# Kernel tuning notes

Measured on AMD Instinct MI355X. Metric: run time of the kernel, lower is better.

The kernel has to match this reference:

```python
"""Hybrid residual block for a chunk-causal streaming encoder (Hymba-style parallel head groups).

Each layer: h = RMSNorm(x); one combined input projection produces, for two parallel head groups,
  - multi-scale pooling mixer (PoolFormer style): value path (POOL_WIDTH) + SiLU gate path (POOL_WIDTH)
  - chunked attention with clipped relative-position bias (U2 / streaming Conformer style):
    q, k, v (ATTN_WIDTH each) + SiLU gate path (ATTN_WIDTH)
Branch outputs are gated, concatenated over head groups, passed through one output projection
and added to the residual stream. A final RMSNorm is applied after the stack.

Inputs:  x (BATCH, SEQ, D_MODEL) float32 plus per-layer parameters (leading DEPTH axis).
Output:  (BATCH, SEQ, D_MODEL).
"""
import math
import jax, jax.numpy as jnp
from jax import lax

D_MODEL = 1024
BATCH = 8
SEQ = 8192
DEPTH = 1

CHUNK = 64
MIX_WIDTH = D_MODEL
POOL_WIDTH = MIX_WIDTH // 2
ATTN_WIDTH = MIX_WIDTH - POOL_WIDTH
POOL_WINDOWS = (2, 4, 8, 16)
N_POOL_GROUPS = len(POOL_WINDOWS)
POOL_GROUP_DIM = POOL_WIDTH // N_POOL_GROUPS
HEAD_DIM = 64
N_HEADS = ATTN_WIDTH // HEAD_DIM
LEFT_CHUNKS = 8
BAND = (LEFT_CHUNKS + 1) * CHUNK
MAX_REL = 64
N_REL = 2 * MAX_REL + 1
IN_PROJ_WIDTH = 2 * POOL_WIDTH + 4 * ATTN_WIDTH
EPS = 1e-6
MASK_VALUE = -1e30


def rms_norm(x, g):
    xf = x.astype(jnp.float32)
    y = xf * lax.rsqrt(jnp.mean(xf * xf, axis=-1, keepdims=True) + EPS)
    return (y * g.astype(jnp.float32)).astype(x.dtype)


def multiscale_pool(v, pool_w, pool_scale):
    """Causal multi-scale pooling mixer. v: (B, S, POOL_WIDTH) -> (B, S, POOL_WIDTH)."""
    S = v.shape[1]
    vf = v.astype(jnp.float32)
    cs = jnp.pad(jnp.cumsum(vf, axis=1), ((0, 0), (1, 0), (0, 0)))
    t = jnp.arange(S)
    diffs = []
    for gi, w in enumerate(POOL_WINDOWS):
        sl = slice(gi * POOL_GROUP_DIM, (gi + 1) * POOL_GROUP_DIM)
        cs_g = cs[..., sl]
        lo = jnp.maximum(t + 1 - w, 0)
        win_sum = cs_g[:, 1:] - jnp.take(cs_g, lo, axis=1)
        count = (t + 1 - lo).astype(jnp.float32)[None, :, None]
        diffs.append(win_sum / count - vf[..., sl])
    d = jnp.stack(diffs, axis=2)
    y = jnp.einsum('bsgc,gcd->bsgd', d, pool_w.astype(jnp.float32))
    y = y.reshape(y.shape[0], S, POOL_WIDTH) * pool_scale.astype(jnp.float32)
    return y.astype(v.dtype)


def chunked_rel_attention(q, k, v, rel_bias):
    """Chunk-causal banded attention. q,k,v: (B, S, H, Dh); each chunk reads itself + LEFT_CHUNKS previous chunks."""
    B, S, H, Dh = q.shape
    n_chunks = S // CHUNK
    pad = LEFT_CHUNKS * CHUNK
    kp = jnp.pad(k, ((0, 0), (pad, 0), (0, 0), (0, 0)))
    vp = jnp.pad(v, ((0, 0), (pad, 0), (0, 0), (0, 0)))
    qc = jnp.moveaxis(q.reshape(B, n_chunks, CHUNK, H, Dh), 1, 0)
    i = jnp.arange(CHUNK)
    j = jnp.arange(BAND)
    rel = j[None, :] - pad - i[:, None]
    rel_idx = jnp.clip(rel, -MAX_REL, MAX_REL) + MAX_REL
    bias = rel_bias.astype(jnp.float32)[:, rel_idx]
    scale = 1.0 / math.sqrt(Dh)

    def one_chunk(args):
        c, qb = args
        start = c * CHUNK
        kb = lax.dynamic_slice_in_dim(kp, start, BAND, axis=1)
        vb = lax.dynamic_slice_in_dim(vp, start, BAND, axis=1)
        s = jnp.einsum('bqhd,bkhd->bhqk', qb, kb).astype(jnp.float32) * scale + bias[None]
        valid = (start + j - pad) >= 0
        s = jnp.where(valid[None, None, None, :], s, MASK_VALUE)
        p = jax.nn.softmax(s, axis=-1)
        return jnp.einsum('bhqk,bkhd->bqhd', p.astype(vb.dtype), vb)

    out = lax.map(one_chunk, (jnp.arange(n_chunks), qc))
    return jnp.moveaxis(out, 0, 1).reshape(B, S, H * Dh)


def setup_inputs(seed: int = 0) -> dict:
    key = jax.random.key(seed)
    ks = jax.random.split(key, 9)
    x = jax.random.normal(ks[0], (BATCH, SEQ, D_MODEL), jnp.float32)
    norm_gain = 1.0 + 0.02 * jax.random.normal(ks[1], (DEPTH, D_MODEL), jnp.float32)
    w_in = jax.random.normal(ks[2], (DEPTH, D_MODEL, IN_PROJ_WIDTH), jnp.float32) * D_MODEL ** -0.5
    pool_w = jax.random.normal(ks[3], (DEPTH, N_POOL_GROUPS, POOL_GROUP_DIM, POOL_GROUP_DIM), jnp.float32) * POOL_GROUP_DIM ** -0.5
    pool_scale = 1.0 + 0.02 * jax.random.normal(ks[4], (DEPTH, POOL_WIDTH), jnp.float32)
    rel_bias = 0.5 * jax.random.normal(ks[5], (DEPTH, N_HEADS, N_REL), jnp.float32)
    w_out = jax.random.normal(ks[6], (DEPTH, MIX_WIDTH, D_MODEL), jnp.float32) * MIX_WIDTH ** -0.5
    final_norm_gain = 1.0 + 0.02 * jax.random.normal(ks[7], (D_MODEL,), jnp.float32)
    return {"x": x, "norm_gain": norm_gain, "w_in": w_in, "pool_w": pool_w,
            "pool_scale": pool_scale, "rel_bias": rel_bias, "w_out": w_out,
            "final_norm_gain": final_norm_gain}


def reference(x, norm_gain, w_in, pool_w, pool_scale, rel_bias, w_out, final_norm_gain):
    B, S, _ = x.shape
    for layer in range(DEPTH):
        h = rms_norm(x, norm_gain[layer])
        proj = jnp.einsum('bsd,de->bse', h, w_in[layer])
        o = 0
        pool_v = proj[..., o:o + POOL_WIDTH]; o += POOL_WIDTH
        pool_g = proj[..., o:o + POOL_WIDTH]; o += POOL_WIDTH
        q = proj[..., o:o + ATTN_WIDTH]; o += ATTN_WIDTH
        k = proj[..., o:o + ATTN_WIDTH]; o += ATTN_WIDTH
        v = proj[..., o:o + ATTN_WIDTH]; o += ATTN_WIDTH
        attn_g = proj[..., o:o + ATTN_WIDTH]
        y_pool = multiscale_pool(pool_v, pool_w[layer], pool_scale[layer]) * jax.nn.silu(pool_g)
        qh = q.reshape(B, S, N_HEADS, HEAD_DIM)
        kh = k.reshape(B, S, N_HEADS, HEAD_DIM)
        vh = v.reshape(B, S, N_HEADS, HEAD_DIM)
        y_attn = chunked_rel_attention(qh, kh, vh, rel_bias[layer]) * jax.nn.silu(attn_g)
        y = jnp.concatenate([y_pool, y_attn], axis=-1)
        x = x + jnp.einsum('bse,ed->bsd', y, w_out[layer])
    return rms_norm(x, final_norm_gain)
```

## Files before the change

### kernel.hip

```cpp
#include <hip/hip_runtime.h>
#include <hip/hip_cooperative_groups.h>
#include <cstdio>
#include <cstdint>
__device__ __forceinline__ float xsum32(float v) { auto rr = __builtin_amdgcn_permlane32_swap(__builtin_bit_cast(unsigned, v), __builtin_bit_cast(unsigned, v), false, false); return __builtin_bit_cast(float, (unsigned)rr[0]) + __builtin_bit_cast(float, (unsigned)rr[1]); }
__device__ __forceinline__ float xmax32(float v) { auto rr = __builtin_amdgcn_permlane32_swap(__builtin_bit_cast(unsigned, v), __builtin_bit_cast(unsigned, v), false, false); return fmaxf(__builtin_bit_cast(float, (unsigned)rr[0]), __builtin_bit_cast(float, (unsigned)rr[1])); }
__device__ __forceinline__ float xsum16(float v) { auto rr = __builtin_amdgcn_permlane16_swap(__builtin_bit_cast(unsigned, v), __builtin_bit_cast(unsigned, v), false, false); return __builtin_bit_cast(float, (unsigned)rr[0]) + __builtin_bit_cast(float, (unsigned)rr[1]); }
namespace pg8 {
#define PG8_LAS __attribute__((address_space(3)))
typedef unsigned short bf16_t;
typedef short bf16x8 __attribute__((ext_vector_type(8)));
typedef float f32x4 __attribute__((ext_vector_type(4)));
typedef unsigned u32x4 __attribute__((ext_vector_type(4)));
constexpr int BM = 256, BK = 64, HALF = 128, HTB = HALF * BK * 2  , STAGE_BYTES = 8 * HTB, NXCD = 8, WGM = 8;

__host__ __device__ __forceinline__ int lds_byte(int r, int c) { const int st = (r >> 4) * 2 + (c >> 5), rr = r & 15, cc = c & 31, ob = rr * 64 + cc * 2; return st * 1024 + (ob ^ (((ob >> 9) & 1) << 5)); }
__host__ __device__ __forceinline__ void stage_rc(int b, int& R, int& C) { const int st = b / 1024, sb = b % 1024, swz = sb ^ (((sb >> 9) & 1) << 5); R = (st >> 1) * 16 + swz / 64; C = (st & 1) * 32 + (swz % 64) / 2; }
__host__ __device__ __forceinline__ int perm32(int rho) { const int n = rho >> 4, i = rho & 15; return 8 * (i >> 2) + 4 * n + (i & 3); }

struct Unit { int pm, pn; };
struct Gemm { const bf16_t* A; const bf16_t* Bt; int M, N, K; };

struct StaticOrder {
    int nM, nN, nwg, G, c;
    __host__ __device__ void init(int M, int N, int G_, int c_) { nM = M / BM; nN = N / BM; nwg = nM * nN; G = G_; c = c_; }
    __host__ __device__ bool next(int i, Unit& u) const {
        const long L = (long)i * G + c; if (L >= nwg) return false;
        int wgid = (int)L; { const int q = nwg / NXCD, r = nwg % NXCD, xcd = wgid % NXCD, off = wgid / NXCD; wgid = (xcd < r ? xcd * (q + 1) : r * (q + 1) + (xcd - r) * q) + off; }
        const int nig = WGM * nN, gid = wgid / nig, fm = gid * WGM, gsz = (nM - fm) < WGM ? (nM - fm) : WGM;
        u.pm = fm + ((wgid % nig) % gsz); u.pn = (wgid % nig) / gsz; return true;
    }
    __device__ __forceinline__ void a_ready(const Unit&) const {}
    __device__ __forceinline__ void done(const Unit&) const {}
};

__device__ __forceinline__ unsigned cvt_pk_bf16(float lo, float hi) { unsigned r; asm volatile("v_cvt_pk_bf16_f32 %0, %1, %2" : "=v"(r) : "v"(lo), "v"(hi)); return r; }
__device__ __forceinline__ unsigned short bf16_1(float v) { return (unsigned short)(cvt_pk_bf16(v, v) & 0xffffu); }
struct EpiProj {
    static constexpr bool PERM = true, AFTER_DRAIN = false;
    bf16_t* P; bf16_t* KF; bf16_t* VF;
    __device__ __forceinline__ void operator()(const f32x4 (&acc)[2][2][4][2], const Unit& u, int wr, int wc, int fr, int fq) const {
        const int row0 = u.pm * BM + wr * 64 + fr, col0 = u.pn * BM + wc * 32 + 8 * fq;
        if (u.pn == 6 || u.pn == 7) {
            const int b = row0 >> 13, s0 = row0 & 8191;
#pragma unroll
            for (int ai = 0; ai < 2; ++ai)
#pragma unroll
                for (int m = 0; m < 4; ++m) { const int s = s0 + ai * HALF + m * 16;
#pragma unroll
                    for (int bj = 0; bj < 2; ++bj) { const int ck = col0 - 1536 + bj * HALF, h = ck >> 6, d0 = ck & 63;
                        const size_t idx = ((((((size_t)(b * 8 + h) * 256 + (s >> 5)) * 4 + (d0 >> 4)) * 2 + ((d0 >> 3) & 1)) * 32 + (s & 31))) * 8;
                        const f32x4 v0 = acc[ai][bj][m][0], v1 = acc[ai][bj][m][1];
                        u32x4 w; w.x = cvt_pk_bf16(v0[0], v0[1]); w.y = cvt_pk_bf16(v0[2], v0[3]); w.z = cvt_pk_bf16(v1[0], v1[1]); w.w = cvt_pk_bf16(v1[2], v1[3]);
                        *(u32x4*)(KF + idx) = w; } }
        } else if (u.pn == 8 || u.pn == 9) {
            const int b = row0 >> 13, s0 = row0 & 8191;
#pragma unroll
            for (int ai = 0; ai < 2; ++ai)
#pragma unroll
                for (int m = 0; m < 4; ++m) { const int s = s0 + ai * HALF + m * 16;
                    const int sj = ((s >> 3) & 1) * 4 + (s & 3), shi = (s >> 2) & 1, ss2 = (s >> 4) & 1, sblk = s >> 5;
#pragma unroll
                    for (int bj = 0; bj < 2; ++bj) { const int cv = col0 - 2048 + bj * HALF, h = cv >> 6, d0 = cv & 63;
                        bf16_t* base = VF + (((((((size_t)(b * 8 + h) * 256 + sblk) * 2 + ss2) * 2 + (d0 >> 5)) * 2 + shi) * 32 + (d0 & 31))) * 8 + sj;
#pragma unroll
                        for (int n = 0; n < 2; ++n)
#pragma unroll
                            for (int e = 0; e < 4; ++e) base[(4 * n + e) * 8] = bf16_1(acc[ai][bj][m][n][e]); } }
        } else {
#pragma unroll
            for (int ai = 0; ai < 2; ++ai)
#pragma unroll
                for (int m = 0; m < 4; ++m) { bf16_t* rowp = P + (size_t)(row0 + ai * HALF + m * 16) * 3072 + col0;
#pragma unroll
                    for (int bj = 0; bj < 2; ++bj) { const f32x4 v0 = acc[ai][bj][m][0], v1 = acc[ai][bj][m][1];
                        u32x4 w; w.x = cvt_pk_bf16(v0[0], v0[1]); w.y = cvt_pk_bf16(v0[2], v0[3]); w.z = cvt_pk_bf16(v1[0], v1[1]); w.w = cvt_pk_bf16(v1[2], v1[3]);
                        *(u32x4*)(rowp + bj * HALF) = w; } }
        }
    }
};
struct EpiOut {
    static constexpr bool PERM = false, AFTER_DRAIN = false;
    const float* X; float* O; unsigned long long* rowacc; const float* gain;
    __device__ __forceinline__ void operator()(f32x4 (&acc)[2][2][4][2], const Unit& u, int wr, int wc, int fr, int fq) const {
        const int row0 = u.pm * BM + wr * 64 + fr, col0 = u.pn * BM + wc * 32 + 4 * fq;
#pragma unroll
        for (int ai = 0; ai < 2; ++ai)
#pragma unroll
            for (int m = 0; m < 4; ++m) { const int row = row0 + ai * HALF + m * 16; const size_t off = (size_t)row * 1024 + col0; float ss = 0.f;
#pragma unroll
                for (int bj = 0; bj < 2; ++bj)
#pragma unroll
                    for (int n = 0; n < 2; ++n) { const f32x4 xv = *(const f32x4*)(X + off + bj * HALF + n * 16); const f32x4 o = xv + acc[ai][bj][m][n];
                        acc[ai][bj][m][n] = o; ss += (o[0] * o[0] + o[1] * o[1]) + (o[2] * o[2] + o[3] * o[3]); }
                ss = xsum16(ss); ss = xsum32(ss);
                if (fq == 0) { const unsigned long long q = (unsigned long long)(ss * 1048576.0f + 0.5f);
                    (void)__hip_atomic_fetch_add(rowacc + row, (q << 8) | 1ull, __ATOMIC_RELAXED, __HIP_MEMORY_SCOPE_AGENT); } }
        f32x4 gv[2][2];
#pragma unroll
        for (int bj = 0; bj < 2; ++bj)
#pragma unroll
            for (int n = 0; n < 2; ++n) gv[bj][n] = *(const f32x4*)(gain + col0 + bj * HALF + n * 16);
        unsigned long long w[8];
        { unsigned sp = 0;
          for (;;) { bool ok = true;
#pragma unroll
              for (int t = 0; t < 8; ++t) { w[t] = __hip_atomic_load(rowacc + row0 + (t >> 2) * HALF + (t & 3) * 16, __ATOMIC_RELAXED, __HIP_MEMORY_SCOPE_AGENT); ok = ok && ((w[t] & 255ull) == 16ull); }
              if (__builtin_amdgcn_ballot_w64(!ok) == 0ull) break;
              __builtin_amdgcn_s_sleep(1); if (++sp > (1u << 20)) break; } }
#pragma unroll
        for (int ai = 0; ai < 2; ++ai)
#pragma unroll
            for (int m = 0; m < 4; ++m) { const int t = ai * 4 + m; const int row = row0 + ai * HALF + m * 16; const size_t off = (size_t)row * 1024 + col0;
                const float tot = (float)(w[t] >> 8) * (1.0f / 1048576.0f);
                const float rstd = 1.0f / sqrtf(tot * (1.f / 1024.f) + 1e-6f);
#pragma unroll
                for (int bj = 0; bj < 2; ++bj)
#pragma unroll
                    for (int n = 0; n < 2; ++n) __builtin_nontemporal_store(acc[ai][bj][m][n] * rstd * gv[bj][n], (f32x4*)(O + off + bj * HALF + n * 16)); }
    }
};
template <class Epi, class Sched, bool ALIGN_EPI = false, bool SP2 = false>
__device__ __forceinline__ void gemm_phase(PG8_LAS unsigned char* lds, const Gemm g, const Sched& S, const Epi& E, int wave_in) {
    int wv_ = wave_in; asm volatile("" : "+s"(wv_));
    int tid_ = (int)__builtin_amdgcn_mbcnt_hi(~0u, __builtin_amdgcn_mbcnt_lo(~0u, 0u)) + 64 * wv_; asm volatile("" : "+v"(tid_));
    const int tid = tid_, wid = __builtin_amdgcn_readfirstlane(tid >> 6), lane = tid & 63, wr = wid >> 2, wc = wid & 3, fr = lane & 15, fq = lane >> 4;
    const int K = g.K, nt = K / BK;
    unsigned voffA[2], voffB[2];
#pragma unroll
    for (int i = 0; i < 2; ++i) { int R, C; stage_rc(tid * 16 + i * 8192, R, C); const int Rb = Epi::PERM ? ((R & ~31) + perm32(R & 31)) : R;
        voffA[i] = (unsigned)(R * K + C) * 2u; voffB[i] = (unsigned)(Rb * K + C) * 2u; }
    const size_t kstep = (size_t)(BK * 2);
    const size_t hstep = (size_t)HALF * K * 2;
    const size_t tstep = 2 * hstep;
    const unsigned ldsw = (unsigned)wid * 1024u;
    const int aoff = lds_byte(wr * 64 + fr, fq * 8), boff = lds_byte(wc * 32 + fr, fq * 8);
#define PG8_SA(b, h) (((b) * 2 + (h)) * HTB)
#define PG8_SB(b, h) ((4 + (b) * 2 + (h)) * HTB)
#define PG8_STAGE(bufoff, gbase, voff) do { _Pragma("unroll") for (int _i = 0; _i < 2; ++_i) \
        __builtin_amdgcn_global_load_lds((const unsigned*)((const char*)(gbase) + (voff)[_i]), (PG8_LAS unsigned*)(lds + (bufoff) + ldsw + _i * 8192), 16, 0, 0); } while (0)
#define PG8_LDA(dst, b, h) do { _Pragma("unroll") for (int m = 0; m < 4; ++m) _Pragma("unroll") for (int k = 0; k < 2; ++k) dst[m][k] = *(const PG8_LAS bf16x8*)(lds + PG8_SA(b, h) + aoff + m * 2048 + k * 1024); } while (0)
#define PG8_LDB(dst, b, h) do { _Pragma("unroll") for (int n = 0; n < 2; ++n) _Pragma("unroll") for (int k = 0; k < 2; ++k) dst[n][k] = *(const PG8_LAS bf16x8*)(lds + PG8_SB(b, h) + boff + n * 2048 + k * 1024); } while (0)
#define PG8_MMA(ai, bj, At, Bt) do { __builtin_amdgcn_s_setprio(1); _Pragma("unroll") for (int m = 0; m < 4; ++m) _Pragma("unroll") for (int n = 0; n < 2; ++n) _Pragma("unroll") for (int k = 0; k < 2; ++k) \
        acc[ai][bj][m][n] = __builtin_amdgcn_mfma_f32_16x16x32_bf16(Bt[n][k], At[m][k], acc[ai][bj][m][n], 0, 0, 0); __builtin_amdgcn_s_setprio(0); } while (0)
#define PG8_WAIT_V(n) asm volatile("s_waitcnt vmcnt(" #n ")" ::: "memory")
#define PG8_WAIT_L(n) asm volatile("s_waitcnt lgkmcnt(" #n ")" ::: "memory")
#define PG8_BAR __builtin_amdgcn_s_barrier()
#define PG8_SCHED __builtin_amdgcn_sched_barrier(0)
    Unit cur, nxt; int ui = 0;
    if (!S.next(0, cur)) return;
    f32x4 acc[2][2][4][2];
#pragma unroll
    for (int a = 0; a < 2; ++a)
#pragma unroll
        for (int b = 0; b < 2; ++b)
#pragma unroll
            for (int m = 0; m < 4; ++m)
#pragma unroll
                for (int n = 0; n < 2; ++n) acc[a][b][m][n] = (f32x4){0.f, 0.f, 0.f, 0.f};
    bf16x8 At[4][2], B0[2][2], B1[2][2];
    const char* cA = (const char*)g.A + (size_t)cur.pm * tstep; const char* cB = (const char*)g.Bt + (size_t)cur.pn * tstep;
    S.a_ready(cur);
    if constexpr (SP2) {
        PG8_STAGE(PG8_SB(0, 0), cB, voffB); PG8_STAGE(PG8_SB(0, 1), cB + hstep, voffB); PG8_STAGE(PG8_SA(0, 0), cA, voffA); PG8_STAGE(PG8_SA(0, 1), cA + hstep, voffA);
        if (wr == 1) PG8_BAR;
        PG8_WAIT_V(2); PG8_BAR;
        PG8_STAGE(PG8_SB(1, 0), cB + kstep, voffB); PG8_STAGE(PG8_SA(1, 0), cA + kstep, voffA); PG8_STAGE(PG8_SB(1, 1), cB + hstep + kstep, voffB);
        PG8_WAIT_V(6); PG8_BAR;
    } else {
        PG8_STAGE(PG8_SB(0, 0), cB, voffB); PG8_STAGE(PG8_SA(0, 0), cA, voffA); PG8_STAGE(PG8_SB(0, 1), cB + hstep, voffB); PG8_STAGE(PG8_SA(0, 1), cA + hstep, voffA);
        if (wr == 1) PG8_BAR;
        PG8_WAIT_V(4); PG8_BAR;
        PG8_STAGE(PG8_SB(1, 0), cB + kstep, voffB); PG8_STAGE(PG8_SA(1, 0), cA + kstep, voffA); PG8_STAGE(PG8_SB(1, 1), cB + hstep + kstep, voffB);
        PG8_WAIT_V(6); PG8_BAR;
    }
    for (;;) {
        const bool has_next = S.next(ui + 1, nxt);
        const char* nA = has_next ? (const char*)g.A + (size_t)nxt.pm * tstep : cA; const char* nB = has_next ? (const char*)g.Bt + (size_t)nxt.pn * tstep : cB;
        for (int t = 0; t < nt; t += 2) {
            const bool last = (t == nt - 2);
            const char* a1 = cA + (size_t)(t + 1) * kstep;
            const char* a2 = last ? nA : cA + (size_t)(t + 2) * kstep; const char* b2 = last ? nB : cB + (size_t)(t + 2) * kstep;
            const char* a3 = a2 + kstep; const char* b3 = b2 + kstep;
            if (last && has_next) S.a_ready(nxt);
            if constexpr (SP2) {
            PG8_LDB(B0, 0, 0); PG8_LDB(B1, 0, 1); PG8_SCHED; PG8_LDA(At, 0, 0); PG8_STAGE(PG8_SA(1, 1), a1 + hstep, voffA);
            PG8_WAIT_V(8); PG8_WAIT_L(0); PG8_BAR; PG8_MMA(0, 0, At, B0); PG8_MMA(0, 1, At, B1); PG8_BAR; PG8_SCHED;
            PG8_LDA(At, 0, 1); PG8_STAGE(PG8_SB(0, 0), b2, voffB); PG8_STAGE(PG8_SB(0, 1), b2 + hstep, voffB); PG8_STAGE(PG8_SA(0, 0), a2, voffA);
            PG8_WAIT_V(8); PG8_WAIT_L(0); PG8_BAR; PG8_MMA(1, 0, At, B0); PG8_MMA(1, 1, At, B1); PG8_BAR; PG8_SCHED;
            PG8_LDB(B0, 1, 0); PG8_LDB(B1, 1, 1); PG8_SCHED; PG8_LDA(At, 1, 0); PG8_STAGE(PG8_SA(0, 1), a2 + hstep, voffA);
            PG8_WAIT_V(8); PG8_WAIT_L(0); PG8_BAR; PG8_MMA(0, 0, At, B0); PG8_MMA(0, 1, At, B1); PG8_BAR; PG8_SCHED;
            PG8_LDA(At, 1, 1); PG8_STAGE(PG8_SB(1, 0), b3, voffB); PG8_STAGE(PG8_SB(1, 1), b3 + hstep, voffB); PG8_STAGE(PG8_SA(1, 0), a3, voffA);
            PG8_WAIT_V(8); PG8_WAIT_L(0); PG8_BAR; PG8_MMA(1, 0, At, B0); PG8_MMA(1, 1, At, B1); PG8_BAR; PG8_SCHED;
            } else {
            PG8_LDB(B0, 0, 0); PG8_SCHED; PG8_LDA(At, 0, 0); PG8_STAGE(PG8_SA(1, 1), a1 + hstep, voffA);
            PG8_WAIT_L(8); PG8_BAR; PG8_WAIT_L(0); PG8_MMA(0, 0, At, B0); PG8_BAR; PG8_SCHED;
            PG8_LDB(B1, 0, 1); PG8_STAGE(PG8_SB(0, 0), b2, voffB);
            PG8_BAR; PG8_WAIT_L(0); PG8_MMA(0, 1, At, B1); PG8_BAR;
            PG8_LDA(At, 0, 1); PG8_STAGE(PG8_SA(0, 0), a2, voffA);
            PG8_BAR; PG8_WAIT_L(0); PG8_MMA(1, 0, At, B0); PG8_BAR; PG8_SCHED;
            PG8_STAGE(PG8_SB(0, 1), b2 + hstep, voffB);
            PG8_WAIT_V(6); PG8_BAR; PG8_MMA(1, 1, At, B1); PG8_BAR;
            PG8_LDB(B0, 1, 0); PG8_SCHED; PG8_LDA(At, 1, 0); PG8_STAGE(PG8_SA(0, 1), a2 + hstep, voffA);
            PG8_WAIT_L(8); PG8_BAR; PG8_WAIT_L(0); PG8_MMA(0, 0, At, B0); PG8_BAR; PG8_SCHED;
            PG8_LDB(B1, 1, 1); PG8_STAGE(PG8_SB(1, 0), b3, voffB);
            PG8_BAR; PG8_WAIT_L(0); PG8_MMA(0, 1, At, B1); PG8_BAR;
            PG8_LDA(At, 1, 1); PG8_STAGE(PG8_SA(1, 0), a3, voffA);
            PG8_BAR; PG8_WAIT_L(0); PG8_MMA(1, 0, At, B0); PG8_BAR; PG8_SCHED;
            PG8_STAGE(PG8_SB(1, 1), b3 + hstep, voffB);
            PG8_WAIT_V(6); PG8_BAR; PG8_MMA(1, 1, At, B1); PG8_BAR;
            }
        }
        if constexpr (ALIGN_EPI) { if (wr == 0) PG8_BAR; }
        if constexpr (!Epi::AFTER_DRAIN) { E(acc, cur, wr, wc, fr, fq); S.done(cur); }
        if (!has_next) break;
#pragma unroll
        for (int a = 0; a < 2; ++a)
#pragma unroll
            for (int b = 0; b < 2; ++b)
#pragma unroll
                for (int m = 0; m < 4; ++m)
#pragma unroll
                    for (int n = 0; n < 2; ++n) acc[a][b][m][n] = (f32x4){0.f, 0.f, 0.f, 0.f};
        cur = nxt; cA = nA; cB = nB; ++ui;
        if constexpr (ALIGN_EPI) { if (wr == 1) PG8_BAR; }
    }
    PG8_WAIT_V(0);
    if constexpr (!ALIGN_EPI) { if (wr == 0) PG8_BAR; }
    PG8_BAR;
    if constexpr (Epi::AFTER_DRAIN) { E.fused(acc, cur, wr, wc, fr, fq, lds, wid, lane); S.done(cur); }
#undef PG8_SA
#undef PG8_SB
#undef PG8_STAGE
#undef PG8_LDA
#undef PG8_LDB
#undef PG8_MMA
#undef PG8_WAIT_V
#undef PG8_WAIT_L
#undef PG8_BAR
#undef PG8_SCHED
}
}
#ifndef PG8_SP2
#define PG8_SP2 true
#endif
#ifndef PG8_ALIGN
#define PG8_ALIGN true
#endif
namespace cg = cooperative_groups;
#define LAS __attribute__((address_space(3)))
typedef unsigned short bf16;
typedef float f32x4 __attribute__((ext_vector_type(4)));
typedef float f32x16 __attribute__((ext_vector_type(16)));
typedef short bf16x8 __attribute__((ext_vector_type(8)));
typedef unsigned u32x4 __attribute__((ext_vector_type(4)));
typedef unsigned u32x2 __attribute__((ext_vector_type(2)));

constexpr int NWAVES = 8;
constexpr int BATCH = 8, SEQ = 8192, DM = 1024, M = BATCH * SEQ, NPROJ = 3072, CHUNK = 64, NCHUNK = SEQ / CHUNK;
constexpr float EPS = 1e-6f, LOG2E = 1.4426950408889634f, SCL = 0.125f * 1.4426950408889634f;
constexpr size_t MiB = 1u << 20;
constexpr size_t WS_WINT = 1 * MiB, WS_WOUTT = 8 * MiB, WS_POOLWT = 10 * MiB, WS_PART = 12 * MiB, WS_XN = 16 * MiB, WS_PROJ = 144 * MiB, WS_VT = 528 * MiB, WS_Y = 592 * MiB, WS_KF = 720 * MiB, WS_END = 784 * MiB;
constexpr int LDS_BYTES = 147456;

__device__ __forceinline__ unsigned f2bf(float f) { unsigned u = __builtin_bit_cast(unsigned, f); return (u + 0x7fffu + ((u >> 16) & 1u)) >> 16; }
__device__ __forceinline__ unsigned pk2(float lo, float hi) { return f2bf(lo) | (f2bf(hi) << 16); }
typedef float f32x2_t __attribute__((ext_vector_type(2))); typedef __bf16 bf16x2_t __attribute__((ext_vector_type(2)));
__device__ __forceinline__ unsigned pkbf(float lo, float hi) { f32x2_t v = {lo, hi}; bf16x2_t b = __builtin_convertvector(v, bf16x2_t); return __builtin_bit_cast(unsigned, b); }
__device__ __forceinline__ float bf_lo(unsigned w) { return __builtin_bit_cast(float, w << 16); }
__device__ __forceinline__ float bf_hi(unsigned w) { return __builtin_bit_cast(float, w & 0xffff0000u); }
__device__ __forceinline__ float silu_f(float x) { return x * __builtin_amdgcn_rcpf(1.f + __builtin_amdgcn_exp2f(-x * LOG2E)); }
__device__ __forceinline__ float wave_sum(float v) {
#pragma unroll
    for (int o = 1; o < 64; o <<= 1) v += __shfl_xor(v, o);
    return v;
}

template <bool POOLF> __device__ __forceinline__ void p0_transpose_item(const float* W, int K, int N, bf16* WT, LAS float* scr, int item, int lane) {
    const int nblk = N / 32, kb = item / nblk, nb = item % nblk, k0 = 64 * kb, n0 = 32 * nb;
#pragma unroll 8
    for (int i = 0; i < 32; ++i) { const int kk = 2 * i + (lane >> 5); scr[kk * 33 + (lane & 31)] = W[(size_t)(k0 + kk) * N + n0 + (lane & 31)]; }
    asm volatile("s_waitcnt lgkmcnt(0)" ::: "memory");
    const int c = lane & 7;
#pragma unroll
    for (int j = 0; j < 4; ++j) { const int n = (lane >> 3) + 8 * j; const LAS float* s = scr + (8 * c) * 33 + n;
        u32x4 o; o.x = pk2(s[0 * 33], s[1 * 33]); o.y = pk2(s[2 * 33], s[3 * 33]); o.z = pk2(s[4 * 33], s[5 * 33]); o.w = pk2(s[6 * 33], s[7 * 33]);
        if (POOLF) { const int k = k0 + 8 * c, nn = n0 + n; *(u32x4*)(WT + (size_t)(((((k >> 4) * 4 + (nn >> 5)) * 2 + ((k >> 3) & 1)) * 32 + (nn & 31)) * 8)) = o; }
        else *(u32x4*)(WT + (size_t)(n0 + n) * K + k0 + 8 * c) = o; }
    asm volatile("s_waitcnt lgkmcnt(0)" ::: "memory");
}

typedef unsigned v4u __attribute__((ext_vector_type(4)));
#define XB_TMO      128
#define XB_XCNT(j)  (256  + 64 * (j))
#define XB_XSUB(j)  (1280 + 64 * (j))
#define XB_XGEN(j)  (2304 + 64 * (j))
#define XB_TOP      3328
#define XB_TOPGEN   3392
#define XCD_BAR_WORDS 3456
#define XB_SPIN_CAP (1u << 18)

__device__ __forceinline__ unsigned xb_ld(unsigned* p)              { return __hip_atomic_load(p, __ATOMIC_RELAXED, __HIP_MEMORY_SCOPE_AGENT); }
__device__ __forceinline__ unsigned xb_add(unsigned* p, unsigned v) { return __hip_atomic_fetch_add(p, v, __ATOMIC_RELAXED, __HIP_MEMORY_SCOPE_AGENT); }
__device__ __forceinline__ unsigned xb_xcc_id() { return (unsigned)__builtin_amdgcn_s_getreg((3 << 11) | 20) & 0xFu; }
#define XB_SPIN(cond, bar) do { unsigned _sp = 0; while (cond) { __builtin_amdgcn_s_sleep(1); \
    if ((++_sp & 255u) == 0u) { if (xb_ld(&(bar)[XB_TMO])) break; if (_sp > XB_SPIN_CAP) { atomicAdd(&(bar)[XB_TMO], 1u); break; } } } } while (0)

struct XcdBarrier {
    unsigned* bar; unsigned x;
    volatile LAS unsigned* st;
};

__device__ __forceinline__ XcdBarrier xcd_barrier_post(unsigned* bar, volatile LAS unsigned* st) {
    XcdBarrier b; b.bar = bar; b.x = xb_xcc_id(); b.st = st;
    if (threadIdx.x == 0) (void)xb_add(&bar[XB_XCNT(b.x)], 1u);
    return b;
}
__device__ __forceinline__ void xcd_barrier_complete(unsigned* bar, unsigned x, unsigned& nloc, unsigned& nx) {
    const unsigned G = gridDim.x * gridDim.y * gridDim.z;
    unsigned sum, cnt, mine, sp = 0u;
    for (;;) {
        sum = 0u; cnt = 0u; mine = 0u;
#pragma unroll
        for (unsigned j = 0; j < 16; ++j) { const unsigned c = xb_ld(&bar[XB_XCNT(j)]); sum += c; cnt += (c > 0u) ? 1u : 0u; mine = (j == x) ? c : mine; }
        if (sum == G) break;
        __builtin_amdgcn_s_sleep(1);
        if ((++sp & 255u) == 0u) { if (xb_ld(&bar[XB_TMO])) break; if (sp > XB_SPIN_CAP) { atomicAdd(&bar[XB_TMO], 1u); break; } }
    }
    nloc = mine > 0u ? mine : 1u; nx = cnt > 0u ? cnt : 1u;
}

__device__ __forceinline__ void xcd_barrier(const XcdBarrier& b) {
    asm volatile("s_waitcnt vmcnt(0)" ::: "memory");
    __syncthreads();
    if (threadIdx.x == 0) {
        unsigned* bar = b.bar;
        __builtin_amdgcn_s_waitcnt(0);
        unsigned nloc = b.st[0], nx = b.st[1];
        if (nloc == 0u) { xcd_barrier_complete(bar, b.x, nloc, nx); b.st[0] = nloc; b.st[1] = nx; }
        const unsigned old = xb_add(&bar[XB_XSUB(b.x)], 1u);
        const unsigned gen = old / nloc;
        if (old + 1u == (gen + 1u) * nloc) {
            __builtin_amdgcn_fence(__ATOMIC_RELEASE, "agent");
            asm volatile("s_waitcnt vmcnt(0)" ::: "memory");
            const unsigned og = xb_add(&bar[XB_TOP], 1u);
            const unsigned tg = og / nx;
            if (og + 1u == (tg + 1u) * nx) xb_add(&bar[XB_TOPGEN], 1u);
            else XB_SPIN(xb_ld(&bar[XB_TOPGEN]) == tg, bar);
            __builtin_amdgcn_fence(__ATOMIC_ACQUIRE, "agent");
            xb_add(&bar[XB_XGEN(b.x)], 1u);
            asm volatile("s_waitcnt vmcnt(0)" ::: "memory");
        } else {
            XB_SPIN(xb_ld(&bar[XB_XGEN(b.x)]) == gen, bar);
            __builtin_amdgcn_fence(__ATOMIC_ACQUIRE, "agent");
            asm volatile("s_waitcnt vmcnt(0)" ::: "memory");
        }
    }
    __syncthreads();
}

__device__ __forceinline__ int lane_id() { int l = (int)__builtin_amdgcn_mbcnt_hi(~0u, __builtin_amdgcn_mbcnt_lo(~0u, 0u)); asm volatile("" : "+v"(l)); return l; }
struct Args { const float* x; const float* norm_gain; const float* w_in; const float* pool_w; const float* pool_scale; const float* rel_bias; const float* w_out; const float* fgain; float* out; unsigned char* ws; };

constexpr int PROW = 272;
constexpr int WREG = 12800;
template <bool SCALE> __device__ __forceinline__ void epi_tile(LAS unsigned char* wl, const f32x16& v0, const f32x16& v1, float mul, const bf16* gbase, bf16* ybase, const float* scale, int lane) {
    LAS unsigned char* wp = wl + (lane & 31) * PROW + (lane >> 5) * 16;
#pragma unroll
    for (int i4 = 0; i4 < 4; ++i4) {
        *(LAS f32x4*)(wp + i4 * 32) = (f32x4){v0[4 * i4] * mul, v0[4 * i4 + 1] * mul, v0[4 * i4 + 2] * mul, v0[4 * i4 + 3] * mul};
        *(LAS f32x4*)(wp + 128 + i4 * 32) = (f32x4){v1[4 * i4] * mul, v1[4 * i4 + 1] * mul, v1[4 * i4 + 2] * mul, v1[4 * i4 + 3] * mul};
    }
    int lo_ = lane; asm volatile("" : "+v"(lo_));
    const int rr = lo_ >> 4, piece = lo_ & 15;
    const unsigned goff = (unsigned)(rr * NPROJ + 4 * piece), yoff = (unsigned)(rr * DM + 4 * piece);
    f32x4 s = (f32x4){1.f, 1.f, 1.f, 1.f};
    if (SCALE) s = *(const f32x4*)(scale + 4 * piece);
#pragma unroll
    for (int it = 0; it < 8; ++it) { const int row = 4 * it + rr;
        const f32x4 x = *(const LAS f32x4*)(wl + row * PROW + piece * 16);
        const u32x2 gw = *(const u32x2*)(gbase + (goff + (unsigned)(4 * it * NPROJ)));
        const float o0 = x[0] * s[0] * silu_f(bf_lo(gw.x)), o1 = x[1] * s[1] * silu_f(bf_hi(gw.x)), o2 = x[2] * s[2] * silu_f(bf_lo(gw.y)), o3 = x[3] * s[3] * silu_f(bf_hi(gw.y));
        u32x2 ow; ow.x = pkbf(o0, o1); ow.y = pkbf(o2, o3); *(u32x2*)(ybase + (yoff + (unsigned)(4 * it * DM))) = ow; }
}
template <int W> __device__ __forceinline__ void pool_unit(const bf16* proj, const bf16* pwf, const float* pool_scale, bf16* Y, LAS unsigned char* wl, int b, int c, int g, int th, int lane) {
    const int r32 = lane & 31, hi = lane >> 5;
    const int sb = c * CHUNK + th * 32, s = sb + r32; const size_t row = (size_t)b * SEQ + s;
#pragma unroll
    for (int i = 0; i < 12; ++i) { const int r0 = 4 * i + (lane >> 4), r = r0 < 46 ? r0 : 46, piece = lane & 15, u = sb - 15 + r, uc = u > 0 ? u : 0;
        u32x4 w = *(const u32x4*)(proj + ((size_t)b * SEQ + uc) * NPROJ + g * 128 + piece * 8);
        if (u < 0) w = (u32x4){0u, 0u, 0u, 0u};
        *(LAS u32x4*)(wl + r * PROW + piece * 16) = w; }
    const char* wt = (const char*)(pwf + (size_t)g * 128 * 128); const unsigned l16 = (unsigned)lane * 16u;
    const int cnt = (s + 1 < W) ? (s + 1) : W; const float inv = 1.f / (float)cnt;
    f32x16 acc[4];
#pragma unroll
    for (int db = 0; db < 4; ++db)
#pragma unroll
        for (int i = 0; i < 16; ++i) acc[db][i] = 0.f;
#pragma unroll 1
    for (int ks = 0; ks < 8; ++ks) {
        bf16x8 wf[4];
#pragma unroll
        for (int db = 0; db < 4; ++db) wf[db] = *(const bf16x8*)(wt + (ks * 4 + db) * 1024 + l16);
        float sum[8], own[8];
#pragma unroll
        for (int e = 0; e < 8; ++e) { sum[e] = 0.f; own[e] = 0.f; }
        const LAS unsigned char* rp = wl + (r32 + 15) * PROW + (2 * ks + hi) * 16;
#pragma unroll
        for (int i = 0; i < W; ++i) {
            const u32x4 w = *(const LAS u32x4*)(rp - i * PROW);
            const float f[8] = {bf_lo(w.x), bf_hi(w.x), bf_lo(w.y), bf_hi(w.y), bf_lo(w.z), bf_hi(w.z), bf_lo(w.w), bf_hi(w.w)};
#pragma unroll
            for (int e = 0; e < 8; ++e) { sum[e] += f[e]; if (i == 0) own[e] = f[e]; }
        }
        u32x4 o; o.x = pkbf(sum[0] * inv - own[0], sum[1] * inv - own[1]); o.y = pkbf(sum[2] * inv - own[2], sum[3] * inv - own[3]);
        o.z = pkbf(sum[4] * inv - own[4], sum[5] * inv - own[5]); o.w = pkbf(sum[6] * inv - own[6], sum[7] * inv - own[7]);
        const bf16x8 df = __builtin_bit_cast(bf16x8, o);
#pragma unroll
        for (int db = 0; db < 4; ++db) acc[db] = __builtin_amdgcn_mfma_f32_32x32x16_bf16(wf[db], df, acc[db], 0, 0, 0);
    }
    const size_t row0 = (size_t)b * SEQ + sb;
    epi_tile<true>(wl, acc[0], acc[1], 1.f, proj + row0 * NPROJ + (512 + g * 128), Y + row0 * DM + g * 128, pool_scale + g * 128, lane);
    epi_tile<true>(wl, acc[2], acc[3], 1.f, proj + row0 * NPROJ + (512 + g * 128 + 64), Y + row0 * DM + (g * 128 + 64), pool_scale + (g * 128 + 64), lane);
}
__device__ __forceinline__ void attn_unit(const bf16* proj, const bf16* KF, const bf16* VF, bf16* Y, const LAS float* tab, LAS unsigned char* wl, int b, int c, int h, int lane) {
    const int r32 = lane & 31, hi = lane >> 5;
    const int jstart = (c < 8) ? (8 - c) : 0;
    const char* kbase = (const char*)(KF + (size_t)(b * 8 + h) * 256 * 2048);
    const char* vbase = (const char*)(VF + (size_t)(b * 8 + h) * 256 * 2048);
    const unsigned l16 = (unsigned)lane * 16u;
#pragma unroll
    for (int qh = 0; qh < 2; ++qh) { const size_t rowq = (size_t)b * SEQ + c * CHUNK + qh * 32 + r32;
#pragma unroll
        for (int ds = 0; ds < 4; ++ds) { const bf16x8 q = *(const bf16x8*)(proj + rowq * NPROJ + 1024 + h * 64 + 16 * ds + 8 * hi); *(LAS bf16x8*)(wl + (qh * 4 + ds) * 1024 + l16) = q; } }
    bf16x8 kf[8];
    { const int kblk = (c - 8 + jstart) * 2;
#pragma unroll
        for (int t = 0; t < 8; ++t) kf[t] = *(const bf16x8*)(kbase + (size_t)kblk * 4096 + t * 1024 + l16); }
    float m[2] = {-1e30f, -1e30f}, l[2] = {0.f, 0.f}; f32x16 o[2][2];
#pragma unroll
    for (int qh = 0; qh < 2; ++qh)
#pragma unroll
        for (int db = 0; db < 2; ++db)
#pragma unroll
            for (int i = 0; i < 16; ++i) o[qh][db][i] = 0.f;
    for (int j = jstart; j <= 8; ++j) {
        const int kblk = (c - 8 + j) * 2;
        __builtin_amdgcn_sched_barrier(0);
        bf16x8 vf[8];
#pragma unroll
        for (int t = 0; t < 8; ++t) vf[t] = *(const bf16x8*)(vbase + (size_t)kblk * 4096 + t * 1024 + l16);
        __builtin_amdgcn_sched_barrier(0);
#pragma unroll
        for (int qh = 0; qh < 2; ++qh) {
            const int dq = 4 * hi - (qh * 32 + r32);
            f32x16 sc[2];
            { bf16x8 qf[4];
#pragma unroll
              for (int ds = 0; ds < 4; ++ds) qf[ds] = *(const LAS bf16x8*)(wl + (qh * 4 + ds) * 1024 + l16);
#pragma unroll
              for (int kb = 0; kb < 2; ++kb) {
#pragma unroll
                for (int i = 0; i < 16; ++i) sc[kb][i] = 0.f;
#pragma unroll
                for (int ds = 0; ds < 4; ++ds) sc[kb] = __builtin_amdgcn_mfma_f32_32x32x16_bf16(kf[kb * 4 + ds], qf[ds], sc[kb], 0, 0, 0);
              } }
            if (qh == 1) {
                __builtin_amdgcn_sched_barrier(0);
                if (j < 8) {
#pragma unroll
                    for (int t = 0; t < 8; ++t) kf[t] = *(const bf16x8*)(kbase + (size_t)(kblk + 2) * 4096 + t * 1024 + l16);
                }
                __builtin_amdgcn_sched_barrier(0);
            }
            if (j <= 6) { const float b0 = tab[0];
#pragma unroll
                for (int kb = 0; kb < 2; ++kb)
#pragma unroll
                    for (int i = 0; i < 16; ++i) sc[kb][i] = sc[kb][i] * SCL + b0;
            } else {
                const LAS float* tp = tab + ((j == 8) ? 64 : (129 + 63)) + dq;
#pragma unroll
                for (int kb = 0; kb < 2; ++kb)
#pragma unroll
                    for (int i = 0; i < 16; ++i) sc[kb][i] = sc[kb][i] * SCL + tp[32 * kb + (i & 3) + 8 * (i >> 2)];
            }
            float mt = sc[0][0];
#pragma unroll
            for (int kb = 0; kb < 2; ++kb)
#pragma unroll
                for (int i = 0; i < 16; ++i) mt = fmaxf(mt, sc[kb][i]);
            mt = xmax32(mt);
            const float mn = fmaxf(m[qh], mt); const float alpha = __builtin_amdgcn_exp2f(m[qh] - mn); m[qh] = mn;
            float ls = 0.f;
#pragma unroll
            for (int kb = 0; kb < 2; ++kb)
#pragma unroll
                for (int i = 0; i < 16; ++i) { const float p = __builtin_amdgcn_exp2f(sc[kb][i] - mn); sc[kb][i] = p; ls += p; }
            l[qh] = l[qh] * alpha + ls;
#pragma unroll
            for (int db = 0; db < 2; ++db)
#pragma unroll
                for (int i = 0; i < 16; ++i) o[qh][db][i] *= alpha;
#pragma unroll
            for (int kb = 0; kb < 2; ++kb)
#pragma unroll
                for (int s2 = 0; s2 < 2; ++s2) {
                    u32x4 pw; pw.x = pkbf(sc[kb][8 * s2 + 0], sc[kb][8 * s2 + 1]); pw.y = pkbf(sc[kb][8 * s2 + 2], sc[kb][8 * s2 + 3]);
                    pw.z = pkbf(sc[kb][8 * s2 + 4], sc[kb][8 * s2 + 5]); pw.w = pkbf(sc[kb][8 * s2 + 6], sc[kb][8 * s2 + 7]);
                    const bf16x8 pf = __builtin_bit_cast(bf16x8, pw);
#pragma unroll
                    for (int db = 0; db < 2; ++db) o[qh][db] = __builtin_amdgcn_mfma_f32_32x32x16_bf16(vf[(kb * 2 + s2) * 2 + db], pf, o[qh][db], 0, 0, 0);
                }
        }
    }
#pragma unroll
    for (int qh = 0; qh < 2; ++qh) {
        const float lt = xsum32(l[qh]); const float inv = 1.f / lt;
        const size_t row0 = (size_t)b * SEQ + c * CHUNK + qh * 32;
        epi_tile<false>(wl, o[qh][0], o[qh][1], inv, proj + row0 * NPROJ + (2560 + h * 64), Y + row0 * DM + (512 + h * 64), nullptr, lane);
    }
}

__global__ void __launch_bounds__(NWAVES * 64, 2) fwd_mega(Args a) {
    extern __shared__ __attribute__((aligned(16))) unsigned char lds[];
    cg::grid_group grid = cg::this_grid();
    const int wave = __builtin_amdgcn_readfirstlane((int)threadIdx.x >> 6);
    const int G = gridDim.x, bx = blockIdx.x; const int vcu = (G % 8 == 0) ? (bx % 8) * (G / 8) + bx / 8 : bx;
    unsigned char* ws = a.ws;
    bf16* WinT = (bf16*)(ws + WS_WINT); bf16* WoutT = (bf16*)(ws + WS_WOUTT); bf16* PoolWT = (bf16*)(ws + WS_POOLWT);
    float* part = (float*)(ws + WS_PART); bf16* XN = (bf16*)(ws + WS_XN); bf16* PROJ = (bf16*)(ws + WS_PROJ); bf16* VF = (bf16*)(ws + WS_VT); bf16* KF = (bf16*)(ws + WS_KF); bf16* Y = (bf16*)(ws + WS_Y);
    const int gw = vcu * NWAVES + wave, NGW = G * NWAVES;
    volatile LAS unsigned* xst = (volatile LAS unsigned*)((LAS unsigned char*)lds + 131072);
    if (threadIdx.x < 2) xst[threadIdx.x] = 0u;
    __syncthreads();
    const XcdBarrier xbar = xcd_barrier_post((unsigned*)ws, xst);

    {
        const int lane = lane_id();
        LAS float* scr = (LAS float*)((LAS unsigned char*)lds + wave * 16384);
        constexpr int I_IN = (DM / 64) * (NPROJ / 32), I_OUT = (DM / 64) * (DM / 32), I_PW = (128 / 64) * (128 / 32);
        constexpr int NITEMS = I_IN + I_OUT + 4 * I_PW;
        for (int it = gw; it < NITEMS; it += NGW) {
            int r = it;
            if (r < I_IN) { p0_transpose_item<false>(a.w_in, DM, NPROJ, WinT, scr, r, lane); continue; } r -= I_IN;
            if (r < I_OUT) { p0_transpose_item<false>(a.w_out, DM, DM, WoutT, scr, r, lane); continue; } r -= I_OUT;
            const int g = r / I_PW; r -= g * I_PW;
            p0_transpose_item<true>(a.pool_w + (size_t)g * 128 * 128, 128, 128, PoolWT + (size_t)g * 128 * 128, scr, r, lane);
        }
        f32x4 gv[4];
#pragma unroll
        for (int j = 0; j < 4; ++j) gv[j] = ((const f32x4*)a.norm_gain)[lane + 64 * j];
        for (int m0 = gw * 8; m0 < M; m0 += NGW * 8) {
            f32x4 v[8][4];
#pragma unroll
            for (int r = 0; r < 8; ++r) { const f32x4* xr = (const f32x4*)(a.x + (size_t)(m0 + r) * DM) + lane;
#pragma unroll
                for (int j = 0; j < 4; ++j) v[r][j] = __builtin_nontemporal_load(xr + 64 * j); }
#pragma unroll
            for (int r = 0; r < 8; ++r) { float ss = 0.f;
#pragma unroll
                for (int j = 0; j < 4; ++j) ss += (v[r][j][0] * v[r][j][0] + v[r][j][1] * v[r][j][1]) + (v[r][j][2] * v[r][j][2] + v[r][j][3] * v[r][j][3]);
                const float rstd = 1.0f / sqrtf(wave_sum(ss) * (1.f / DM) + EPS);
                unsigned long long* o8 = (unsigned long long*)(XN + (size_t)(m0 + r) * DM) + lane;
#pragma unroll
                for (int j = 0; j < 4; ++j) { const f32x4 t = v[r][j] * rstd * gv[j]; o8[64 * j] = (unsigned long long)pkbf(t[0], t[1]) | ((unsigned long long)pkbf(t[2], t[3]) << 32); } }
        }
    }
    if (a.ws == nullptr) grid.sync();
    xcd_barrier(xbar);

    {
        pg8::Gemm g{XN, WinT, M, NPROJ, DM}; pg8::StaticOrder S; S.init(M, NPROJ, G, bx);
        pg8::EpiProj E{PROJ, KF, VF};
        pg8::gemm_phase<pg8::EpiProj, pg8::StaticOrder, PG8_ALIGN, PG8_SP2>((PG8_LAS unsigned char*)lds, g, S, E, wave);
    }
    xcd_barrier(xbar);

    {
        LAS float* tab = (LAS float*)((LAS unsigned char*)lds + NWAVES * WREG);
        LAS unsigned char* wl = (LAS unsigned char*)lds + wave * WREG;
        const int lane = lane_id(), tid = wave * 64 + lane;
        for (int i = tid; i < 8 * 256; i += NWAVES * 64) { const int hh = i >> 8, e = i & 255;
            const int src_i = (e < 129) ? e : ((e - 129 - 63) > 0 ? (e - 129 - 63) : 0); tab[i] = a.rel_bias[hh * 129 + src_i] * LOG2E; }
        __syncthreads();
        for (int unit = vcu; unit < BATCH * NCHUNK; unit += G) {
            const int b = unit / NCHUNK, c = unit % NCHUNK;
            const int g = ((wave >> 1) + (unit / G)) & 3, th = wave & 1;
            int ln = lane; asm volatile("" : "+v"(ln));
            switch (g) {
                case 0: pool_unit<2>(PROJ, PoolWT, a.pool_scale, Y, wl, b, c, 0, th, ln); break;
                case 1: pool_unit<4>(PROJ, PoolWT, a.pool_scale, Y, wl, b, c, 1, th, ln); break;
                case 2: pool_unit<8>(PROJ, PoolWT, a.pool_scale, Y, wl, b, c, 2, th, ln); break;
                default: pool_unit<16>(PROJ, PoolWT, a.pool_scale, Y, wl, b, c, 3, th, ln); break;
            }
            asm volatile("" : "+v"(ln));
            attn_unit(PROJ, KF, VF, Y, tab + wave * 256, wl, b, c, wave, ln);
        }
    }
    xcd_barrier(xbar);

    {
        pg8::Gemm g{Y, WoutT, M, DM, DM}; pg8::StaticOrder S; S.init(M, DM, G, bx);
        pg8::EpiOut E{a.x, a.out, (unsigned long long*)(ws + 131072), a.fgain};
        pg8::gemm_phase<pg8::EpiOut, pg8::StaticOrder, PG8_ALIGN, PG8_SP2>((PG8_LAS unsigned char*)lds, g, S, E, wave);
    }
}

extern "C" void kernel_launch(void* const* d_in, const int* in_sizes, int n_in, void* d_out, int out_size, void* d_ws, size_t ws_size, hipStream_t stream) {
    static int grid = 0;
    if (grid == 0) {
        if (n_in != 8 || in_sizes[0] != M * DM || out_size != M * DM || ws_size < WS_END) { fprintf(stderr, "kernel_launch: unexpected shapes (n_in %d, in0 %d, out %d, ws %zu); nothing launched\n", n_in, n_in > 0 ? in_sizes[0] : -1, out_size, ws_size); grid = -1; return; }
        int dev = 0, cus = 0, per_cu = 0;
        if (hipGetDevice(&dev) != hipSuccess || hipDeviceGetAttribute(&cus, hipDeviceAttributeMultiprocessorCount, dev) != hipSuccess) { fprintf(stderr, "kernel_launch: device query failed\n"); grid = -1; return; }
        if (hipFuncSetAttribute((const void*)fwd_mega, hipFuncAttributeMaxDynamicSharedMemorySize, LDS_BYTES) != hipSuccess) { fprintf(stderr, "kernel_launch: hipFuncSetAttribute failed\n"); grid = -1; return; }
        if (hipOccupancyMaxActiveBlocksPerMultiprocessor(&per_cu, (const void*)fwd_mega, NWAVES * 64, LDS_BYTES) != hipSuccess || per_cu < 1) { fprintf(stderr, "kernel_launch: occupancy query gave %d blocks per CU\n", per_cu); (void)hipGetLastError(); grid = -1; return; }
        grid = cus * per_cu;
    }
    if (grid < 0) return;
    if (hipMemsetAsync(d_ws, 0, 131072 + 524288, stream) != hipSuccess) { fprintf(stderr, "kernel_launch: hipMemsetAsync failed\n"); return; }
    Args a{};
    a.x = (const float*)d_in[0]; a.norm_gain = (const float*)d_in[1]; a.w_in = (const float*)d_in[2]; a.pool_w = (const float*)d_in[3]; a.pool_scale = (const float*)d_in[4];
    a.rel_bias = (const float*)d_in[5]; a.w_out = (const float*)d_in[6]; a.fgain = (const float*)d_in[7]; a.out = (float*)d_out; a.ws = (unsigned char*)d_ws;
    void* args[] = {&a};
    hipError_t e = hipLaunchCooperativeKernel((const void*)fwd_mega, dim3(grid), dim3(NWAVES * 64), args, LDS_BYTES, stream);
    if (e != hipSuccess) fprintf(stderr, "kernel_launch: cooperative launch failed: %s (grid %d)\n", hipGetErrorString(e), grid);
}
```

Baseline: 918.7 us.

## Prefetch pool weights and gates, add lazy softmax rescaling in attention

The pooling unit now loads its projection weights into double-buffered registers ahead of use and fully unrolls the k-loop, issuing the next weight and gate loads while MFMAs run. In attention, the online softmax only rescales the accumulators when the new tile max exceeds the running max by more than a threshold (checked per wave by ballot), and folds the constant bias into the exp argument for far tiles. Gate loads for the epilogue are hoisted ahead of the LDS transpose. This raises register pressure and relies on the lazy max staying within fp32 exp range.

```diff
diff --git a/kernel.hip b/kernel.hip
--- a/kernel.hip
+++ b/kernel.hip
@@ -363,65 +363,91 @@
 
 constexpr int PROW = 272;
 constexpr int WREG = 12800;
-template <bool SCALE> __device__ __forceinline__ void epi_tile(LAS unsigned char* wl, const f32x16& v0, const f32x16& v1, float mul, const bf16* gbase, bf16* ybase, const float* scale, int lane) {
+struct Gates { u32x2 g[8]; };
+__device__ __forceinline__ void gate_load(Gates& G, const bf16* gbase, int lane) {
+    const unsigned goff = (unsigned)((lane >> 4) * NPROJ + 4 * (lane & 15));
+#pragma unroll
+    for (int it = 0; it < 8; ++it) G.g[it] = *(const u32x2*)(gbase + (goff + (unsigned)(4 * it * NPROJ)));
+}
+template <bool SCALE> __device__ __forceinline__ void epi_tile(LAS unsigned char* wl, const f32x16& v0, const f32x16& v1, float mul, const Gates& G, bf16* ybase, const float* scale, int lane) {
     LAS unsigned char* wp = wl + (lane & 31) * PROW + (lane >> 5) * 16;
 #pragma unroll
     for (int i4 = 0; i4 < 4; ++i4) {
         *(LAS f32x4*)(wp + i4 * 32) = (f32x4){v0[4 * i4] * mul, v0[4 * i4 + 1] * mul, v0[4 * i4 + 2] * mul, v0[4 * i4 + 3] * mul};
         *(LAS f32x4*)(wp + 128 + i4 * 32) = (f32x4){v1[4 * i4] * mul, v1[4 * i4 + 1] * mul, v1[4 * i4 + 2] * mul, v1[4 * i4 + 3] * mul};
     }
-    int lo_ = lane; asm volatile("" : "+v"(lo_));
-    const int rr = lo_ >> 4, piece = lo_ & 15;
-    const unsigned goff = (unsigned)(rr * NPROJ + 4 * piece), yoff = (unsigned)(rr * DM + 4 * piece);
+    const int rr = lane >> 4, piece = lane & 15;
+    const unsigned yoff = (unsigned)(rr * DM + 4 * piece);
     f32x4 s = (f32x4){1.f, 1.f, 1.f, 1.f};
     if (SCALE) s = *(const f32x4*)(scale + 4 * piece);
 #pragma unroll
     for (int it = 0; it < 8; ++it) { const int row = 4 * it + rr;
         const f32x4 x = *(const LAS f32x4*)(wl + row * PROW + piece * 16);
-        const u32x2 gw = *(const u32x2*)(gbase + (goff + (unsigned)(4 * it * NPROJ)));
+        const u32x2 gw = G.g[it];
         const float o0 = x[0] * s[0] * silu_f(bf_lo(gw.x)), o1 = x[1] * s[1] * silu_f(bf_hi(gw.x)), o2 = x[2] * s[2] * silu_f(bf_lo(gw.y)), o3 = x[3] * s[3] * silu_f(bf_hi(gw.y));
         u32x2 ow; ow.x = pkbf(o0, o1); ow.y = pkbf(o2, o3); *(u32x2*)(ybase + (yoff + (unsigned)(4 * it * DM))) = ow; }
 }
+template <int W> __device__ __forceinline__ bf16x8 pool_window(const LAS unsigned char* rp, float inv) {
+    float sum[8], own[8];
+#pragma unroll
+    for (int e = 0; e < 8; ++e) { sum[e] = 0.f; own[e] = 0.f; }
+#pragma unroll
+    for (int i = 0; i < W; ++i) {
+        const u32x4 w = *(const LAS u32x4*)(rp - i * PROW);
+        const float f[8] = {bf_lo(w.x), bf_hi(w.x), bf_lo(w.y), bf_hi(w.y), bf_lo(w.z), bf_hi(w.z), bf_lo(w.w), bf_hi(w.w)};
+#pragma unroll
+        for (int e = 0; e < 8; ++e) { sum[e] += f[e]; if (i == 0) own[e] = f[e]; }
+        if ((i & 3) == 3) __builtin_amdgcn_sched_barrier(0);
+    }
+    u32x4 o; o.x = pkbf(sum[0] * inv - own[0], sum[1] * inv - own[1]); o.y = pkbf(sum[2] * inv - own[2], sum[3] * inv - own[3]);
+    o.z = pkbf(sum[4] * inv - own[4], sum[5] * inv - own[5]); o.w = pkbf(sum[6] * inv - own[6], sum[7] * inv - own[7]);
+    return __builtin_bit_cast(bf16x8, o);
+}
 template <int W> __device__ __forceinline__ void pool_unit(const bf16* proj, const bf16* pwf, const float* pool_scale, bf16* Y, LAS unsigned char* wl, int b, int c, int g, int th, int lane) {
     const int r32 = lane & 31, hi = lane >> 5;
-    const int sb = c * CHUNK + th * 32, s = sb + r32; const size_t row = (size_t)b * SEQ + s;
+    const int sb = c * CHUNK + th * 32, s = sb + r32;
+    const char* wt = (const char*)(pwf + (size_t)g * 128 * 128); const unsigned l16 = (unsigned)lane * 16u;
+    bf16x8 wfx[8], wfy[8];
+#pragma unroll
+    for (int t = 0; t < 8; ++t) wfx[t] = *(const bf16x8*)(wt + t * 1024 + l16);
+#pragma unroll
+    for (int t = 0; t < 8; ++t) wfy[t] = *(const bf16x8*)(wt + (8 + t) * 1024 + l16);
 #pragma unroll
     for (int i = 0; i < 12; ++i) { const int r0 = 4 * i + (lane >> 4), r = r0 < 46 ? r0 : 46, piece = lane & 15, u = sb - 15 + r, uc = u > 0 ? u : 0;
         u32x4 w = *(const u32x4*)(proj + ((size_t)b * SEQ + uc) * NPROJ + g * 128 + piece * 8);
         if (u < 0) w = (u32x4){0u, 0u, 0u, 0u};
         *(LAS u32x4*)(wl + r * PROW + piece * 16) = w; }
-    const char* wt = (const char*)(pwf + (size_t)g * 128 * 128); const unsigned l16 = (unsigned)lane * 16u;
     const int cnt = (s + 1 < W) ? (s + 1) : W; const float inv = 1.f / (float)cnt;
+    const LAS unsigned char* rp0 = wl + (r32 + 15) * PROW + hi * 16;
     f32x16 acc[4];
 #pragma unroll
     for (int db = 0; db < 4; ++db)
 #pragma unroll
         for (int i = 0; i < 16; ++i) acc[db][i] = 0.f;
-#pragma unroll 1
-    for (int ks = 0; ks < 8; ++ks) {
-        bf16x8 wf[4];
-#pragma unroll
-        for (int db = 0; db < 4; ++db) wf[db] = *(const bf16x8*)(wt + (ks * 4 + db) * 1024 + l16);
-        float sum[8], own[8];
-#pragma unroll
-        for (int e = 0; e < 8; ++e) { sum[e] = 0.f; own[e] = 0.f; }
-        const LAS unsigned char* rp = wl + (r32 + 15) * PROW + (2 * ks + hi) * 16;
-#pragma unroll
-        for (int i = 0; i < W; ++i) {
-            const u32x4 w = *(const LAS u32x4*)(rp - i * PROW);
-            const float f[8] = {bf_lo(w.x), bf_hi(w.x), bf_lo(w.y), bf_hi(w.y), bf_lo(w.z), bf_hi(w.z), bf_lo(w.w), bf_hi(w.w)};
-#pragma unroll
-            for (int e = 0; e < 8; ++e) { sum[e] += f[e]; if (i == 0) own[e] = f[e]; }
-        }
-        u32x4 o; o.x = pkbf(sum[0] * inv - own[0], sum[1] * inv - own[1]); o.y = pkbf(sum[2] * inv - own[2], sum[3] * inv - own[3]);
-        o.z = pkbf(sum[4] * inv - own[4], sum[5] * inv - own[5]); o.w = pkbf(sum[6] * inv - own[6], sum[7] * inv - own[7]);
-        const bf16x8 df = __builtin_bit_cast(bf16x8, o);
-#pragma unroll
-        for (int db = 0; db < 4; ++db) acc[db] = __builtin_amdgcn_mfma_f32_32x32x16_bf16(wf[db], df, acc[db], 0, 0, 0);
-    }
     const size_t row0 = (size_t)b * SEQ + sb;
-    epi_tile<true>(wl, acc[0], acc[1], 1.f, proj + row0 * NPROJ + (512 + g * 128), Y + row0 * DM + g * 128, pool_scale + g * 128, lane);
-    epi_tile<true>(wl, acc[2], acc[3], 1.f, proj + row0 * NPROJ + (512 + g * 128 + 64), Y + row0 * DM + (g * 128 + 64), pool_scale + (g * 128 + 64), lane);
+    Gates g0, g1;
+#pragma unroll
+    for (int kp = 0; kp < 4; ++kp) {
+#pragma unroll
+        for (int k2 = 0; k2 < 2; ++k2) { const int ks = 2 * kp + k2;
+            const bf16x8 df = pool_window<W>(rp0 + ks * 32, inv);
+#pragma unroll
+            for (int db = 0; db < 4; ++db) acc[db] = __builtin_amdgcn_mfma_f32_32x32x16_bf16((kp & 1) ? wfy[k2 * 4 + db] : wfx[k2 * 4 + db], df, acc[db], 0, 0, 0);
+            __builtin_amdgcn_sched_barrier(0); }
+        if (kp == 0) {
+#pragma unroll
+            for (int t = 0; t < 8; ++t) wfx[t] = *(const bf16x8*)(wt + (16 + t) * 1024 + l16);
+        }
+        if (kp == 1) {
+#pragma unroll
+            for (int t = 0; t < 8; ++t) wfy[t] = *(const bf16x8*)(wt + (24 + t) * 1024 + l16);
+        }
+        if (kp == 2) gate_load(g0, proj + row0 * NPROJ + (512 + g * 128), lane);
+        __builtin_amdgcn_sched_barrier(0);
+    }
+    gate_load(g1, proj + row0 * NPROJ + (512 + g * 128 + 64), lane);
+    epi_tile<true>(wl, acc[0], acc[1], 1.f, g0, Y + row0 * DM + g * 128, pool_scale + g * 128, lane);
+    epi_tile<true>(wl, acc[2], acc[3], 1.f, g1, Y + row0 * DM + (g * 128 + 64), pool_scale + (g * 128 + 64), lane);
 }
 __device__ __forceinline__ void attn_unit(const bf16* proj, const bf16* KF, const bf16* VF, bf16* Y, const LAS float* tab, LAS unsigned char* wl, int b, int c, int h, int lane) {
     const int r32 = lane & 31, hi = lane >> 5;
@@ -473,12 +499,8 @@
                 }
                 __builtin_amdgcn_sched_barrier(0);
             }
-            if (j <= 6) { const float b0 = tab[0];
-#pragma unroll
-                for (int kb = 0; kb < 2; ++kb)
-#pragma unroll
-                    for (int i = 0; i < 16; ++i) sc[kb][i] = sc[kb][i] * SCL + b0;
-            } else {
+            const bool cb_tile = (j <= 6);
+            if (!cb_tile) {
                 const LAS float* tp = tab + ((j == 8) ? 64 : (129 + 63)) + dq;
 #pragma unroll
                 for (int kb = 0; kb < 2; ++kb)
@@ -491,17 +513,28 @@
 #pragma unroll
                 for (int i = 0; i < 16; ++i) mt = fmaxf(mt, sc[kb][i]);
             mt = xmax32(mt);
-            const float mn = fmaxf(m[qh], mt); const float alpha = __builtin_amdgcn_exp2f(m[qh] - mn); m[qh] = mn;
+            const float b0 = tab[0];
+            const float mts = cb_tile ? (mt * SCL + b0) : mt;
+            if (__builtin_amdgcn_ballot_w64(mts > m[qh] + 8.0f) != 0ull) {
+                const float mn = fmaxf(m[qh], mts); const float alpha = __builtin_amdgcn_exp2f(m[qh] - mn); m[qh] = mn; l[qh] *= alpha;
+#pragma unroll
+                for (int db = 0; db < 2; ++db)
+#pragma unroll
+                    for (int i = 0; i < 16; ++i) o[qh][db][i] *= alpha;
+            }
             float ls = 0.f;
-#pragma unroll
-            for (int kb = 0; kb < 2; ++kb)
-#pragma unroll
-                for (int i = 0; i < 16; ++i) { const float p = __builtin_amdgcn_exp2f(sc[kb][i] - mn); sc[kb][i] = p; ls += p; }
-            l[qh] = l[qh] * alpha + ls;
-#pragma unroll
-            for (int db = 0; db < 2; ++db)
-#pragma unroll
-                for (int i = 0; i < 16; ++i) o[qh][db][i] *= alpha;
+            if (cb_tile) { const float cb = b0 - m[qh];
+#pragma unroll
+                for (int kb = 0; kb < 2; ++kb)
+#pragma unroll
+                    for (int i = 0; i < 16; ++i) { const float p = __builtin_amdgcn_exp2f(sc[kb][i] * SCL + cb); sc[kb][i] = p; ls += p; }
+            } else { const float mr = m[qh];
+#pragma unroll
+                for (int kb = 0; kb < 2; ++kb)
+#pragma unroll
+                    for (int i = 0; i < 16; ++i) { const float p = __builtin_amdgcn_exp2f(sc[kb][i] - mr); sc[kb][i] = p; ls += p; }
+            }
+            l[qh] += ls;
 #pragma unroll
             for (int kb = 0; kb < 2; ++kb)
 #pragma unroll
@@ -514,12 +547,13 @@
                 }
         }
     }
-#pragma unroll
-    for (int qh = 0; qh < 2; ++qh) {
-        const float lt = xsum32(l[qh]); const float inv = 1.f / lt;
-        const size_t row0 = (size_t)b * SEQ + c * CHUNK + qh * 32;
-        epi_tile<false>(wl, o[qh][0], o[qh][1], inv, proj + row0 * NPROJ + (2560 + h * 64), Y + row0 * DM + (512 + h * 64), nullptr, lane);
-    }
+    { const size_t row0 = (size_t)b * SEQ + c * CHUNK;
+      Gates g0, g1;
+      gate_load(g0, proj + row0 * NPROJ + (2560 + h * 64), lane);
+      gate_load(g1, proj + (row0 + 32) * NPROJ + (2560 + h * 64), lane);
+      const float inv0 = 1.f / xsum32(l[0]), inv1 = 1.f / xsum32(l[1]);
+      epi_tile<false>(wl, o[0][0], o[0][1], inv0, g0, Y + row0 * DM + (512 + h * 64), nullptr, lane);
+      epi_tile<false>(wl, o[1][0], o[1][1], inv1, g1, Y + (row0 + 32) * DM + (512 + h * 64), nullptr, lane); }
 }
 
 __global__ void __launch_bounds__(NWAVES * 64, 2) fwd_mega(Args a) {
```

Result: faster. 885.2 us (-3.6%).
